# Optimization experiments

Hardware: AMD Instinct MI355X
Metric: run time of the kernel (lower is better)

Reference implementation:

```python
"""Hybrid bidirectional encoder block (1 layer), post-norm with DeepNorm residual scaling.

Inputs (see setup_inputs): x (BATCH, SEQ, D_MODEL) float32 plus per-layer parameters
stacked along a leading DEPTH axis. Output: (BATCH, SEQ, D_MODEL).

Per layer:
  z = x @ W_in  -> [pool input | lru input | lru gelu-gate | 2 merge-gate logits]
  branch A: multi-scale centred mean pooling (windows 2,4,8,16 over 4 channel groups,
            cumulative-sum form) minus identity, per-group linear map, per-channel scale
  branch B: centred width-4 depthwise conv -> bidirectional RG-LRU (separate gates/decay
            per direction, summed) -> * gelu(gate)
  m = sigmoid(gA) * (A @ W_pool_up) + sigmoid(gB) * (B @ W_lru_up);  mix = m @ W_out + b_out
  x = LN1(alpha * x + mix)
  x = LN2(alpha * x + squared-ReLU MLP(x))
"""
import jax, jax.numpy as jnp
from jax import lax

D_MODEL = 2048
BATCH = 2
SEQ = 4096
DEPTH = 1

POOL_WIDTH = D_MODEL
POOL_WINDOWS = (2, 4, 8, 16)
N_POOL_GROUPS = len(POOL_WINDOWS)
POOL_GROUP_WIDTH = POOL_WIDTH // N_POOL_GROUPS
LRU_WIDTH = D_MODEL
LRU_BLOCK = 256
N_LRU_HEADS = LRU_WIDTH // LRU_BLOCK
CONV_WIDTH = 4
LRU_C = 8.0
N_DIRS = 2
N_BRANCHES = 2
D_FF = 4 * D_MODEL
IN_WIDTH = POOL_WIDTH + 2 * LRU_WIDTH + N_BRANCHES * D_MODEL
DN_ALPHA = (2.0 * DEPTH) ** 0.25
DN_BETA = (8.0 * DEPTH) ** -0.25
LN_EPS = 1e-5


def layer_norm(x, g, b):
    xf = x.astype(jnp.float32)
    mu = jnp.mean(xf, axis=-1, keepdims=True)
    xc = xf - mu
    var = jnp.mean(xc * xc, axis=-1, keepdims=True)
    y = xc * lax.rsqrt(var + LN_EPS) * g.astype(jnp.float32) + b.astype(jnp.float32)
    return y.astype(x.dtype)


def multiscale_pool(u, pool_w, pool_scale):
    B, S, P = u.shape
    uf = u.astype(jnp.float32)
    csum = jnp.pad(jnp.cumsum(uf, axis=1), ((0, 0), (1, 0), (0, 0)))
    t = jnp.arange(S)
    outs = []
    for g, w in enumerate(POOL_WINDOWS):
        lo = jnp.clip(t - w // 2, 0, S)
        hi = jnp.clip(t + w // 2, 0, S)
        sl = slice(g * POOL_GROUP_WIDTH, (g + 1) * POOL_GROUP_WIDTH)
        c = csum[:, :, sl]
        mean = (c[:, hi] - c[:, lo]) / (hi - lo).astype(jnp.float32)[None, :, None]
        outs.append(mean - uf[:, :, sl])
    d = jnp.stack(outs, axis=2)
    y = jnp.einsum('bsgi,gio->bsgo', d, pool_w.astype(jnp.float32)).reshape(B, S, P)
    return (y * pool_scale.astype(jnp.float32)).astype(u.dtype)


def centred_depthwise_conv(u, w, b):
    S = u.shape[1]
    left = CONV_WIDTH // 2
    right = CONV_WIDTH - 1 - left
    up = jnp.pad(u, ((0, 0), (left, right), (0, 0)))
    y = b
    for k in range(CONV_WIDTH):
        y = y + up[:, k:k + S, :] * w[k]
    return y


def _lin_combine(p, q):
    a1, b1 = p
    a2, b2 = q
    return a1 * a2, a2 * b1 + b2


def rg_lru(xc, wa, ba, wx, bx, lam, reverse):
    B, S, R = xc.shape
    xf = xc.astype(jnp.float32)
    xh = xf.reshape(B, S, N_LRU_HEADS, LRU_BLOCK)
    r = jax.nn.sigmoid(jnp.einsum('bshi,hio->bsho', xh, wa.astype(jnp.float32)).reshape(B, S, R) + ba.astype(jnp.float32))
    i = jax.nn.sigmoid(jnp.einsum('bshi,hio->bsho', xh, wx.astype(jnp.float32)).reshape(B, S, R) + bx.astype(jnp.float32))
    log_a = -LRU_C * jax.nn.softplus(-lam.astype(jnp.float32)) * r
    a = jnp.exp(log_a)
    inp = jnp.sqrt(-jnp.expm1(2.0 * log_a)) * (i * xf)
    _, h = lax.associative_scan(_lin_combine, (a, inp), axis=1, reverse=reverse)
    return h


def hybrid_mixer(x, w_in, pool_w, pool_scale, conv_w, conv_b, lru_wa, lru_ba, lru_wx, lru_bx,
                 lru_lambda, w_pool_up, w_lru_up, w_out, b_out):
    B, S, D = x.shape
    z = jnp.einsum('bsd,de->bse', x, w_in)
    o1 = POOL_WIDTH
    o2 = o1 + LRU_WIDTH
    o3 = o2 + LRU_WIDTH
    u_pool, u_lru, u_gate, g_logits = z[..., :o1], z[..., o1:o2], z[..., o2:o3], z[..., o3:]
    y_pool = multiscale_pool(u_pool, pool_w, pool_scale)
    xc = centred_depthwise_conv(u_lru, conv_w, conv_b)
    h = (rg_lru(xc, lru_wa[0], lru_ba[0], lru_wx[0], lru_bx[0], lru_lambda[0], False)
         + rg_lru(xc, lru_wa[1], lru_ba[1], lru_wx[1], lru_bx[1], lru_lambda[1], True))
    y_lru = h.astype(x.dtype) * jax.nn.gelu(u_gate)
    g = jax.nn.sigmoid(g_logits.astype(jnp.float32)).astype(x.dtype).reshape(B, S, N_BRANCHES, D)
    m = (g[:, :, 0] * jnp.einsum('bsp,pd->bsd', y_pool, w_pool_up)
         + g[:, :, 1] * jnp.einsum('bsr,rd->bsd', y_lru, w_lru_up))
    return jnp.einsum('bsd,de->bse', m, w_out) + b_out


def sq_relu_mlp(x, w1, b1, w2, b2):
    hdn = jnp.square(jax.nn.relu(jnp.einsum('bsd,df->bsf', x, w1) + b1))
    return jnp.einsum('bsf,fd->bsd', hdn, w2) + b2


def setup_inputs(seed: int = 0) -> dict:
    key = jax.random.key(seed)
    ks = jax.random.split(key, 24)
    f32 = jnp.float32
    L, D, P, R = DEPTH, D_MODEL, POOL_WIDTH, LRU_WIDTH
    nrm = lambda k, shape, s: jax.random.normal(k, shape, f32) * s
    a_base = jax.random.uniform(ks[10], (L, N_DIRS, R), f32, minval=0.9, maxval=0.999)
    s = a_base ** (1.0 / LRU_C)
    lam = jnp.log(s) - jnp.log1p(-s)
    return {
        "x": nrm(ks[0], (BATCH, SEQ, D), 1.0),
        "w_in": nrm(ks[1], (L, D, IN_WIDTH), D ** -0.5),
        "pool_w": nrm(ks[2], (L, N_POOL_GROUPS, POOL_GROUP_WIDTH, POOL_GROUP_WIDTH), POOL_GROUP_WIDTH ** -0.5),
        "pool_scale": 1.0 + nrm(ks[3], (L, P), 0.1),
        "conv_w": nrm(ks[4], (L, CONV_WIDTH, R), CONV_WIDTH ** -0.5),
        "conv_b": nrm(ks[5], (L, R), 0.01),
        "lru_wa": nrm(ks[6], (L, N_DIRS, N_LRU_HEADS, LRU_BLOCK, LRU_BLOCK), LRU_BLOCK ** -0.5),
        "lru_ba": nrm(ks[7], (L, N_DIRS, R), 0.01),
        "lru_wx": nrm(ks[8], (L, N_DIRS, N_LRU_HEADS, LRU_BLOCK, LRU_BLOCK), LRU_BLOCK ** -0.5),
        "lru_bx": nrm(ks[9], (L, N_DIRS, R), 0.01),
        "lru_lambda": lam,
        "w_pool_up": nrm(ks[11], (L, P, D), DN_BETA * P ** -0.5),
        "w_lru_up": nrm(ks[12], (L, R, D), DN_BETA * R ** -0.5),
        "w_out": nrm(ks[13], (L, D, D), DN_BETA * D ** -0.5),
        "b_out": nrm(ks[14], (L, D), 0.01),
        "ln1_g": 1.0 + nrm(ks[15], (L, D), 0.1),
        "ln1_b": nrm(ks[16], (L, D), 0.01),
        "w_ff1": nrm(ks[17], (L, D, D_FF), D ** -0.5),
        "b_ff1": nrm(ks[18], (L, D_FF), 0.01),
        "w_ff2": nrm(ks[19], (L, D_FF, D), DN_BETA * D_FF ** -0.5),
        "b_ff2": nrm(ks[20], (L, D), 0.01),
        "ln2_g": 1.0 + nrm(ks[21], (L, D), 0.1),
        "ln2_b": nrm(ks[22], (L, D), 0.01),
    }


def reference(x, w_in, pool_w, pool_scale, conv_w, conv_b, lru_wa, lru_ba, lru_wx, lru_bx,
              lru_lambda, w_pool_up, w_lru_up, w_out, b_out, ln1_g, ln1_b,
              w_ff1, b_ff1, w_ff2, b_ff2, ln2_g, ln2_b):
    for l in range(DEPTH):
        mix = hybrid_mixer(x, w_in[l], pool_w[l], pool_scale[l], conv_w[l], conv_b[l],
                           lru_wa[l], lru_ba[l], lru_wx[l], lru_bx[l], lru_lambda[l],
                           w_pool_up[l], w_lru_up[l], w_out[l], b_out[l])
        x = layer_norm(DN_ALPHA * x + mix, ln1_g[l], ln1_b[l])
        ff = sq_relu_mlp(x, w_ff1[l], b_ff1[l], w_ff2[l], b_ff2[l])
        x = layer_norm(DN_ALPHA * x + ff, ln2_g[l], ln2_b[l])
    return x
```

## Files before the change

kernel.hip:

```cpp
#include <hip/hip_runtime.h>
#include <hip/hip_cooperative_groups.h>
#include <cstdio>
#include <cstdint>
namespace cg = cooperative_groups;

#ifndef MK_N_LAUNCHES
#define MK_N_LAUNCHES 1
#endif

namespace pg8 {
#define PG8_LAS __attribute__((address_space(3)))
typedef unsigned short bf16_t;
typedef short bf16x8 __attribute__((ext_vector_type(8)));
typedef float f32x4 __attribute__((ext_vector_type(4)));
typedef float f32x2 __attribute__((ext_vector_type(2)));
typedef unsigned u32x4 __attribute__((ext_vector_type(4)));
typedef unsigned u32x2 __attribute__((ext_vector_type(2)));
constexpr int BM = 256, BK = 64, HALF = 128, HTB = HALF * BK * 2, STAGE_BYTES = 8 * HTB, NXCD = 8, WGM = 8;

__host__ __device__ __forceinline__ int lds_byte(int r, int c) { const int st = (r >> 4) * 2 + (c >> 5), rr = r & 15, cc = c & 31, ob = rr * 64 + cc * 2; return st * 1024 + (ob ^ (((ob >> 9) & 1) << 5)); }
__host__ __device__ __forceinline__ void stage_rc(int b, int& R, int& C) { const int st = b / 1024, sb = b % 1024, swz = sb ^ (((sb >> 9) & 1) << 5); R = (st >> 1) * 16 + swz / 64; C = (st & 1) * 32 + (swz % 64) / 2; }
__host__ __device__ __forceinline__ int perm32(int rho) { const int n = rho >> 4, i = rho & 15; return 8 * (i >> 2) + 4 * n + (i & 3); }

struct Unit { int pm, pn; };
struct Gemm { const bf16_t* A; const bf16_t* Bt; int lda, ldb, nt, adiv, astride; };

struct StaticOrder {
    int nM, nN, nwg, G, c;
    __device__ void init(int nM_, int nN_, int G_, int c_) { nM = nM_; nN = nN_; nwg = nM * nN; G = G_; c = c_; }
    __device__ bool next(int i, Unit& u) const {
        const long L = (long)i * G + c; if (L >= nwg) return false;
        int wgid = (int)L; { const int q = nwg / NXCD, r = nwg % NXCD, xcd = wgid % NXCD, off = wgid / NXCD; wgid = (xcd < r ? xcd * (q + 1) : r * (q + 1) + (xcd - r) * q) + off; }
        const int nig = WGM * nN, gid = wgid / nig, fm = gid * WGM, gsz = (nM - fm) < WGM ? (nM - fm) : WGM;
        u.pm = fm + ((wgid % nig) % gsz); u.pn = (wgid % nig) / gsz; return true;
    }
};

__device__ __forceinline__ unsigned cvt_pk_bf16(float lo, float hi) { unsigned r; asm volatile("v_cvt_pk_bf16_f32 %0, %1, %2" : "=v"(r) : "v"(lo), "v"(hi)); return r; }
__device__ __forceinline__ float bf_lo(unsigned w) { return __builtin_bit_cast(float, w << 16); }
__device__ __forceinline__ float bf_hi(unsigned w) { return __builtin_bit_cast(float, w & 0xffff0000u); }
__device__ __forceinline__ float fsigmoid(float v) { return __builtin_amdgcn_rcpf(1.0f + __builtin_amdgcn_exp2f(-1.44269504f * v)); }
__device__ __forceinline__ float gelu_tanh(float v) { const float y = v * (1.0f + 0.044715f * v * v); return v * __builtin_amdgcn_rcpf(1.0f + __builtin_amdgcn_exp2f(-2.30220819f * y)); }
template <int CTRL> __device__ __forceinline__ float dpp(float old, float src) {
    return __builtin_bit_cast(float, __builtin_amdgcn_update_dpp(__builtin_bit_cast(int, old), __builtin_bit_cast(int, src), CTRL, 0xf, 0xf, false));
}
#define EPI_BAR() do { asm volatile("s_waitcnt lgkmcnt(0)" ::: "memory"); __builtin_amdgcn_s_barrier(); asm volatile("" ::: "memory"); } while (0)

typedef f32x4 Acc[2][2][4][2];
constexpr int MT = 8192, DM = 2048;

struct EpiZ {
    static constexpr bool PERM = true, MID = false;
    bf16_t* Z0;
    __device__ __forceinline__ void operator()(Acc& acc, const Unit& u, int wr, int wc, int fr, int fq, PG8_LAS unsigned char*) const {
        const int region = u.pn >> 3;
        bf16_t* base = Z0 + (size_t)region * ((size_t)MT * DM) + (size_t)(u.pm * BM + wr * 64 + fr) * DM + (u.pn & 7) * BM + wc * 32 + 8 * fq;
#pragma unroll
        for (int ai = 0; ai < 2; ++ai)
#pragma unroll
            for (int m = 0; m < 4; ++m) { bf16_t* rowp = base + (size_t)(ai * HALF + m * 16) * DM;
#pragma unroll
                for (int bj = 0; bj < 2; ++bj) { f32x4 v0 = acc[ai][bj][m][0], v1 = acc[ai][bj][m][1];
                    if (region == 2) {
#pragma unroll
                        for (int e = 0; e < 4; ++e) { v0[e] = gelu_tanh(v0[e]); v1[e] = gelu_tanh(v1[e]); }
                    } else if (region >= 3) {
#pragma unroll
                        for (int e = 0; e < 4; ++e) { v0[e] = fsigmoid(v0[e]); v1[e] = fsigmoid(v1[e]); }
                    }
                    u32x4 w; w.x = cvt_pk_bf16(v0[0], v0[1]); w.y = cvt_pk_bf16(v0[2], v0[3]); w.z = cvt_pk_bf16(v1[0], v1[1]); w.w = cvt_pk_bf16(v1[2], v1[3]);
                    *(u32x4*)(rowp + bj * HALF) = w; } }
    }
};
template <int MODE> struct EpiB {
    static constexpr bool PERM = true, MID = false;
    bf16_t* O; int ldc; const float* vec;
    __device__ __forceinline__ void operator()(Acc& acc, const Unit& u, int wr, int wc, int fr, int fq, PG8_LAS unsigned char*) const {
        const int col0 = u.pn * BM + wc * 32 + 8 * fq;
        f32x4 bv[2][2];
#pragma unroll
        for (int bj = 0; bj < 2; ++bj)
#pragma unroll
            for (int n = 0; n < 2; ++n) bv[bj][n] = *(const f32x4*)(vec + col0 + bj * HALF + 4 * n);
        bf16_t* base = O + (size_t)(u.pm * BM + wr * 64 + fr) * ldc + col0;
#pragma unroll
        for (int ai = 0; ai < 2; ++ai)
#pragma unroll
            for (int m = 0; m < 4; ++m) { bf16_t* rowp = base + (size_t)(ai * HALF + m * 16) * ldc;
#pragma unroll
                for (int bj = 0; bj < 2; ++bj) { f32x4 v0, v1;
                    if (MODE == 0) { v0 = acc[ai][bj][m][0] * bv[bj][0]; v1 = acc[ai][bj][m][1] * bv[bj][1]; }
                    else { v0 = acc[ai][bj][m][0] + bv[bj][0]; v1 = acc[ai][bj][m][1] + bv[bj][1];
#pragma unroll
                        for (int e = 0; e < 4; ++e) { const float a = fmaxf(v0[e], 0.f), b = fmaxf(v1[e], 0.f); v0[e] = a * a; v1[e] = b * b; } }
                    u32x4 w; w.x = cvt_pk_bf16(v0[0], v0[1]); w.y = cvt_pk_bf16(v0[2], v0[3]); w.z = cvt_pk_bf16(v1[0], v1[1]); w.w = cvt_pk_bf16(v1[2], v1[3]);
                    *(u32x4*)(rowp + bj * HALF) = w; } }
    }
};
struct EpiMerge {
    static constexpr bool PERM = true, MID = true;
    const bf16_t* GA; const bf16_t* GB; bf16_t* O;
    __device__ __forceinline__ void mid(Acc& acc, const Unit& u, int wr, int wc, int fr, int fq) const {
        const size_t off0 = (size_t)(u.pm * BM + wr * 64 + fr) * DM + u.pn * BM + wc * 32 + 8 * fq;
#pragma unroll
        for (int ai = 0; ai < 2; ++ai)
#pragma unroll
            for (int m = 0; m < 4; ++m) {
#pragma unroll
                for (int bj = 0; bj < 2; ++bj) { const size_t off = off0 + (size_t)(ai * HALF + m * 16) * DM + bj * HALF;
                    const u32x4 a = *(const u32x4*)(GA + off), b = *(const u32x4*)(GB + off);
                    f32x4 r0, r1;
                    r0[0] = bf_lo(a.x) * __builtin_amdgcn_rcpf(bf_lo(b.x)); r0[1] = bf_hi(a.x) * __builtin_amdgcn_rcpf(bf_hi(b.x));
                    r0[2] = bf_lo(a.y) * __builtin_amdgcn_rcpf(bf_lo(b.y)); r0[3] = bf_hi(a.y) * __builtin_amdgcn_rcpf(bf_hi(b.y));
                    r1[0] = bf_lo(a.z) * __builtin_amdgcn_rcpf(bf_lo(b.z)); r1[1] = bf_hi(a.z) * __builtin_amdgcn_rcpf(bf_hi(b.z));
                    r1[2] = bf_lo(a.w) * __builtin_amdgcn_rcpf(bf_lo(b.w)); r1[3] = bf_hi(a.w) * __builtin_amdgcn_rcpf(bf_hi(b.w));
                    acc[ai][bj][m][0] *= r0; acc[ai][bj][m][1] *= r1; }
                asm volatile("" ::: "memory"); }
    }
    __device__ __forceinline__ void operator()(Acc& acc, const Unit& u, int wr, int wc, int fr, int fq, PG8_LAS unsigned char*) const {
        const size_t off0 = (size_t)(u.pm * BM + wr * 64 + fr) * DM + u.pn * BM + wc * 32 + 8 * fq;
#pragma unroll
        for (int ai = 0; ai < 2; ++ai)
#pragma unroll
            for (int m = 0; m < 4; ++m) {
#pragma unroll
                for (int bj = 0; bj < 2; ++bj) { const size_t off = off0 + (size_t)(ai * HALF + m * 16) * DM + bj * HALF;
                    const u32x4 b = *(const u32x4*)(GB + off);
                    const f32x4 v0 = acc[ai][bj][m][0], v1 = acc[ai][bj][m][1];
                    u32x4 w; w.x = cvt_pk_bf16(v0[0] * bf_lo(b.x), v0[1] * bf_hi(b.x)); w.y = cvt_pk_bf16(v0[2] * bf_lo(b.y), v0[3] * bf_hi(b.y));
                    w.z = cvt_pk_bf16(v1[0] * bf_lo(b.z), v1[1] * bf_hi(b.z)); w.w = cvt_pk_bf16(v1[2] * bf_lo(b.w), v1[3] * bf_hi(b.w));
                    *(u32x4*)(O + off) = w; }
                asm volatile("" ::: "memory"); }
    }
};
struct EpiRes {
    static constexpr bool PERM = false, MID = false;
    const float* base; float* out; const float* bias; float alpha;
    __device__ __forceinline__ void operator()(Acc& acc, const Unit& u, int wr, int wc, int fr, int fq, PG8_LAS unsigned char*) const {
        const int col0 = u.pn * BM + wc * 32 + 4 * fq;
        f32x4 bv[2][2];
#pragma unroll
        for (int bj = 0; bj < 2; ++bj)
#pragma unroll
            for (int n = 0; n < 2; ++n) bv[bj][n] = *(const f32x4*)(bias + col0 + bj * HALF + n * 16);
        const size_t off0 = (size_t)(u.pm * BM + wr * 64 + fr) * DM + col0;
#pragma unroll
        for (int ai = 0; ai < 2; ++ai)
#pragma unroll
            for (int m = 0; m < 4; ++m) { const size_t off = off0 + (size_t)(ai * HALF + m * 16) * DM;
#pragma unroll
                for (int bj = 0; bj < 2; ++bj)
#pragma unroll
                    for (int n = 0; n < 2; ++n) { const f32x4 bs = *(const f32x4*)(base + off + bj * HALF + n * 16);
                        *(f32x4*)(out + off + bj * HALF + n * 16) = bs * alpha + acc[ai][bj][m][n] + bv[bj][n]; }
                asm volatile("" ::: "memory"); }
    }
};
#define GATE_SCAN(SHIFT, a, b) do { float ap_, bp_; \
    ap_ = dpp<SHIFT + 1>(1.0f, a); bp_ = dpp<SHIFT + 1>(0.0f, b); b = a * bp_ + b; a = a * ap_; \
    ap_ = dpp<SHIFT + 2>(1.0f, a); bp_ = dpp<SHIFT + 2>(0.0f, b); b = a * bp_ + b; a = a * ap_; \
    ap_ = dpp<SHIFT + 4>(1.0f, a); bp_ = dpp<SHIFT + 4>(0.0f, b); b = a * bp_ + b; a = a * ap_; \
    ap_ = dpp<SHIFT + 8>(1.0f, a); bp_ = dpp<SHIFT + 8>(0.0f, b); b = a * bp_ + b; a = a * ap_; } while (0)
template <int PASS> struct EpiGate {
    static constexpr bool PERM = false, MID = false;
    const bf16_t* XC; const bf16_t* GG; bf16_t* YY; const float* BA; const float* BX; const float* KC; f32x2* AGG;
    __device__ __forceinline__ void operator()(Acc& acc, const Unit& u, int wr, int wc, int fr, int fq, PG8_LAS unsigned char* ldsx) const {
        const int tid = (wr * 4 + wc) * 64 + fq * 16 + fr;
        const int chb = u.pn * 64, cl = wc * 16 + fq * 4, ch0 = chb + cl;
        PG8_LAS float* GS = (PG8_LAS float*)ldsx;
        if (PASS == 2) {
            const int s = tid >> 7, d = (tid >> 6) & 1, c = tid & 63;
            const int sg = u.pm * 4 + s, b0 = sg & ~63;
            const f32x2* ag = AGG + (size_t)d * DM + chb + c;
            float cy = 0.f;
            if (d == 0) { for (int p = b0; p < sg; ++p) { const f32x2 ah = ag[(size_t)p * (2 * DM)]; cy = ah.x * cy + ah.y; } }
            else { for (int p = b0 + 63; p > sg; --p) { const f32x2 ah = ag[(size_t)p * (2 * DM)]; cy = ah.x * cy + ah.y; } }
            GS[tid] = cy;
            EPI_BAR();
        }
        const unsigned rbase = (unsigned)((u.pm * BM + wr * 64 + fr) * DM + ch0);
#define GATE_ELEM(ai, d) do { \
            int cho_ = (d) * DM + ch0; asm volatile("" : "+v"(cho_)); \
            const f32x4 ba_ = *(const f32x4*)(BA + cho_), bx_ = *(const f32x4*)(BX + cho_), kc_ = *(const f32x4*)(KC + cho_); \
            _Pragma("unroll") for (int m = 0; m < 4; ++m) { \
                unsigned xoff = rbase + (unsigned)(((ai) * HALF + m * 16) * DM); asm volatile("" : "+v"(xoff)); \
                const u32x2 xw = *(const u32x2*)(XC + xoff); \
                f32x4 xv; xv[0] = bf_lo(xw.x); xv[1] = bf_hi(xw.x); xv[2] = bf_lo(xw.y); xv[3] = bf_hi(xw.y); \
                _Pragma("unroll") for (int e = 0; e < 4; ++e) { \
                    const float r = fsigmoid(acc[ai][d][m][0][e] + ba_[e]); \
                    const float ig = fsigmoid(acc[ai][d][m][1][e] + bx_[e]); \
                    const float a = __builtin_amdgcn_exp2f(kc_[e] * r); \
                    const float sq = __builtin_amdgcn_sqrtf(fmaxf(1.0f - a * a, 0.f)); \
                    acc[ai][d][m][0][e] = a; acc[ai][d][m][1][e] = sq * (ig * xv[e]); } \
                asm volatile("" ::: "memory"); __builtin_amdgcn_sched_barrier(0); } } while (0)
#pragma unroll
        for (int ai = 0; ai < 2; ++ai) {
            const int s = 2 * ai + wr;
            f32x4 cf = (f32x4){0.f, 0.f, 0.f, 0.f}, cb = cf, Af = (f32x4){1.f, 1.f, 1.f, 1.f}, Ab = Af;
            GATE_ELEM(ai, 0);
            if (PASS == 2) cf = *(const PG8_LAS f32x4*)(GS + (s * 2 + 0) * 64 + cl);
#pragma unroll
            for (int m = 0; m < 4; ++m) {
#pragma unroll
                for (int e = 0; e < 4; ++e) {
                    float a = acc[ai][0][m][0][e], b = acc[ai][0][m][1][e];
                    GATE_SCAN(0x110, a, b);
                    const float h = a * cf[e] + b;
                    acc[ai][0][m][1][e] = h; cf[e] = dpp<0x15F>(0.f, h);
                    if (PASS == 1) Af[e] *= dpp<0x15F>(0.f, a);
                }
                __builtin_amdgcn_sched_barrier(0);
            }
            GATE_ELEM(ai, 1);
            if (PASS == 2) cb = *(const PG8_LAS f32x4*)(GS + (s * 2 + 1) * 64 + cl);
#pragma unroll
            for (int m = 3; m >= 0; --m) {
                f32x4 hb;
#pragma unroll
                for (int e = 0; e < 4; ++e) {
                    float a = acc[ai][1][m][0][e], b = acc[ai][1][m][1][e];
                    GATE_SCAN(0x100, a, b);
                    const float h = a * cb[e] + b;
                    hb[e] = h; cb[e] = dpp<0x150>(0.f, h);
                    if (PASS == 1) Ab[e] *= dpp<0x150>(0.f, a);
                }
                if (PASS == 2) {
                    unsigned goff = rbase + (unsigned)((ai * HALF + m * 16) * DM); asm volatile("" : "+v"(goff));
                    const unsigned yoff = 2u * goff - (unsigned)ch0 + (unsigned)DM;
                    const u32x2 gw = *(const u32x2*)(GG + goff);
                    f32x4 gv; gv[0] = bf_lo(gw.x); gv[1] = bf_hi(gw.x); gv[2] = bf_lo(gw.y); gv[3] = bf_hi(gw.y);
                    const f32x4 y = (acc[ai][0][m][1] + hb) * gv;
                    u32x2 w; w.x = cvt_pk_bf16(y[0], y[1]); w.y = cvt_pk_bf16(y[2], y[3]);
                    *(u32x2*)(YY + yoff) = w;
                }
                asm volatile("" ::: "memory"); __builtin_amdgcn_sched_barrier(0);
            }
            if (PASS == 1) {
                f32x2* ag = AGG + (size_t)(u.pm * 4 + s) * (2 * DM) + ch0;
                if (fr == 15) { *(f32x4*)(ag) = (f32x4){Af[0], cf[0], Af[1], cf[1]}; *(f32x4*)(ag + 2) = (f32x4){Af[2], cf[2], Af[3], cf[3]}; }
                if (fr == 0) { *(f32x4*)(ag + DM) = (f32x4){Ab[0], cb[0], Ab[1], cb[1]}; *(f32x4*)(ag + DM + 2) = (f32x4){Ab[2], cb[2], Ab[3], cb[3]}; }
            }
        }
    }
};

template <class Epi>
__device__ __forceinline__ void gemm_phase(PG8_LAS unsigned char* lds, const Gemm g, const StaticOrder& S, const Epi& E) {
    const int tid = threadIdx.x, wid = __builtin_amdgcn_readfirstlane(tid >> 6), lane = tid & 63, wr = wid >> 2, wc = wid & 3, fr = lane & 15, fq = lane >> 4;
    const int nt = g.nt;
    unsigned voffA[2], voffB[2];
#pragma unroll
    for (int i = 0; i < 2; ++i) { int R, C; stage_rc(tid * 16 + i * 8192, R, C); const int Rb = Epi::PERM ? ((R & ~31) + perm32(R & 31)) : R;
        voffA[i] = (unsigned)(R * g.lda + C) * 2u; voffB[i] = (unsigned)(Rb * g.ldb + C) * 2u; }
    const size_t kstep = (size_t)(BK * 2);
    const size_t hstepA = (size_t)HALF * g.lda * 2, hstepB = (size_t)HALF * g.ldb * 2;
    const unsigned ldsw = (unsigned)wid * 1024u;
    const int aoff = lds_byte(wr * 64 + fr, fq * 8), boff = lds_byte(wc * 32 + fr, fq * 8);
    PG8_LAS unsigned char* ldsx = lds + STAGE_BYTES;
#define PG8_UA(u) ((const char*)g.A + ((size_t)(u).pm * BM * g.lda + (size_t)((u).pn / g.adiv) * g.astride) * 2)
#define PG8_UB(u) ((const char*)g.Bt + (size_t)(u).pn * BM * g.ldb * 2)
#define PG8_SA(b, h) (((b) * 2 + (h)) * HTB)
#define PG8_SB(b, h) ((4 + (b) * 2 + (h)) * HTB)
#define PG8_STAGE(bufoff, gbase, voff) do { _Pragma("unroll") for (int _i = 0; _i < 2; ++_i) \
        __builtin_amdgcn_global_load_lds((const unsigned*)((const char*)(gbase) + (voff)[_i]), (PG8_LAS unsigned*)(lds + (bufoff) + ldsw + _i * 8192), 16, 0, 0); } while (0)
#define PG8_LDA(dst, b, h) do { _Pragma("unroll") for (int m = 0; m < 4; ++m) _Pragma("unroll") for (int k = 0; k < 2; ++k) dst[m][k] = *(const PG8_LAS bf16x8*)(lds + PG8_SA(b, h) + aoff + m * 2048 + k * 1024); } while (0)
#define PG8_LDB(dst, b, h) do { _Pragma("unroll") for (int n = 0; n < 2; ++n) _Pragma("unroll") for (int k = 0; k < 2; ++k) dst[n][k] = *(const PG8_LAS bf16x8*)(lds + PG8_SB(b, h) + boff + n * 2048 + k * 1024); } while (0)
#define PG8_MMA(ai, bj, At, Bt) do { __builtin_amdgcn_s_setprio(1); _Pragma("unroll") for (int m = 0; m < 4; ++m) _Pragma("unroll") for (int n = 0; n < 2; ++n) _Pragma("unroll") for (int k = 0; k < 2; ++k) \
        acc[ai][bj][m][n] = __builtin_amdgcn_mfma_f32_16x16x32_bf16(Bt[n][k], At[m][k], acc[ai][bj][m][n], 0, 0, 0); __builtin_amdgcn_s_setprio(0); } while (0)
#define PG8_WAIT_V(n) asm volatile("s_waitcnt vmcnt(" #n ")" ::: "memory")
#define PG8_WAIT_L(n) asm volatile("s_waitcnt lgkmcnt(" #n ")" ::: "memory")
#define PG8_BAR __builtin_amdgcn_s_barrier()
#define PG8_SCHED __builtin_amdgcn_sched_barrier(0)
    Unit cur, nxt; int ui = 0;
    if (!S.next(0, cur)) return;
    Acc acc;
#pragma unroll
    for (int a = 0; a < 2; ++a)
#pragma unroll
        for (int b = 0; b < 2; ++b)
#pragma unroll
            for (int m = 0; m < 4; ++m)
#pragma unroll
                for (int n = 0; n < 2; ++n) acc[a][b][m][n] = (f32x4){0.f, 0.f, 0.f, 0.f};
    bf16x8 At[4][2], B0[2][2], B1[2][2];
    const char* cA = PG8_UA(cur); const char* cB = PG8_UB(cur);
    PG8_STAGE(PG8_SB(0, 0), cB, voffB); PG8_STAGE(PG8_SB(0, 1), cB + hstepB, voffB); PG8_STAGE(PG8_SA(0, 0), cA, voffA); PG8_STAGE(PG8_SA(0, 1), cA + hstepA, voffA);
    if (wr == 1) PG8_BAR;
    PG8_WAIT_V(2); PG8_BAR;
    PG8_STAGE(PG8_SB(1, 0), cB + kstep, voffB); PG8_STAGE(PG8_SA(1, 0), cA + kstep, voffA); PG8_STAGE(PG8_SB(1, 1), cB + hstepB + kstep, voffB);
    PG8_WAIT_V(6); PG8_BAR;
    for (;;) {
        const bool has_next = S.next(ui + 1, nxt);
        const char* nA = has_next ? PG8_UA(nxt) : cA; const char* nB = has_next ? PG8_UB(nxt) : cB;
        for (int t = 0; t < nt; t += 2) {
            if constexpr (Epi::MID) { if (t == (nt >> 1)) { int fr_ = fr, fq_ = fq; asm volatile("" : "+v"(fr_), "+v"(fq_)); E.mid(acc, cur, wr, wc, fr_, fq_); } }
            const bool last = (t == nt - 2);
            const char* a1 = cA + (size_t)(t + 1) * kstep;
            const char* a2 = last ? nA : cA + (size_t)(t + 2) * kstep; const char* b2 = last ? nB : cB + (size_t)(t + 2) * kstep;
            const char* a3 = a2 + kstep; const char* b3 = b2 + kstep;
            PG8_LDB(B0, 0, 0); PG8_LDB(B1, 0, 1); PG8_SCHED; PG8_LDA(At, 0, 0); PG8_STAGE(PG8_SA(1, 1), a1 + hstepA, voffA);
            PG8_WAIT_V(8); PG8_WAIT_L(0); PG8_BAR; PG8_MMA(0, 0, At, B0); PG8_MMA(0, 1, At, B1); PG8_BAR; PG8_SCHED;
            PG8_LDA(At, 0, 1); PG8_STAGE(PG8_SB(0, 0), b2, voffB); PG8_STAGE(PG8_SB(0, 1), b2 + hstepB, voffB); PG8_STAGE(PG8_SA(0, 0), a2, voffA);
            PG8_WAIT_V(8); PG8_WAIT_L(0); PG8_BAR; PG8_MMA(1, 0, At, B0); PG8_MMA(1, 1, At, B1); PG8_BAR; PG8_SCHED;
            PG8_LDB(B0, 1, 0); PG8_LDB(B1, 1, 1); PG8_SCHED; PG8_LDA(At, 1, 0); PG8_STAGE(PG8_SA(0, 1), a2 + hstepA, voffA);
            PG8_WAIT_V(8); PG8_WAIT_L(0); PG8_BAR; PG8_MMA(0, 0, At, B0); PG8_MMA(0, 1, At, B1); PG8_BAR; PG8_SCHED;
            PG8_LDA(At, 1, 1); PG8_STAGE(PG8_SB(1, 0), b3, voffB); PG8_STAGE(PG8_SB(1, 1), b3 + hstepB, voffB); PG8_STAGE(PG8_SA(1, 0), a3, voffA);
            PG8_WAIT_V(8); PG8_WAIT_L(0); PG8_BAR; PG8_MMA(1, 0, At, B0); PG8_MMA(1, 1, At, B1); PG8_BAR; PG8_SCHED;
        }
        if (wr == 0) PG8_BAR;
        asm volatile("" ::: "memory"); __builtin_amdgcn_sched_barrier(0);
        { int fr_ = fr, fq_ = fq; asm volatile("" : "+v"(fr_), "+v"(fq_)); E(acc, cur, wr, wc, fr_, fq_, ldsx); }
        if (!has_next) break;
#pragma unroll
        for (int a = 0; a < 2; ++a)
#pragma unroll
            for (int b = 0; b < 2; ++b)
#pragma unroll
                for (int m = 0; m < 4; ++m)
#pragma unroll
                    for (int n = 0; n < 2; ++n) acc[a][b][m][n] = (f32x4){0.f, 0.f, 0.f, 0.f};
        cur = nxt; cA = nA; cB = nB; ++ui;
        if (wr == 1) PG8_BAR;
    }
    PG8_WAIT_V(0);
    PG8_BAR;
#undef PG8_UA
#undef PG8_UB
#undef PG8_SA
#undef PG8_SB
#undef PG8_STAGE
#undef PG8_LDA
#undef PG8_LDB
#undef PG8_MMA
#undef PG8_WAIT_V
#undef PG8_WAIT_L
#undef PG8_BAR
#undef PG8_SCHED
}
}

using pg8::bf16_t; using pg8::f32x4; using pg8::f32x2; using pg8::u32x4; using pg8::u32x2;
#define LAS __attribute__((address_space(3)))
constexpr int MT = 8192, DM = 2048, SEQ = 4096, NIN = 10240, FF = 8192;
constexpr float DN_ALPHA = 1.189207115002721f, LN_EPS = 1e-5f;
constexpr size_t MiB = 1u << 20;
constexpr size_t WS_KC = 0, WS_AGG = 296 * MiB;
constexpr size_t WS_WIN = 2 * MiB, WS_XB = 42 * MiB, WS_POOLT = 74 * MiB, WS_WG = 76 * MiB, WS_WUP = 80 * MiB, WS_WOUT = 96 * MiB;
constexpr size_t WS_Z = 104 * MiB;
constexpr size_t WS_UP = WS_Z, WS_UL = WS_Z + 32 * MiB, WS_GG = WS_Z + 64 * MiB, WS_GA = WS_Z + 96 * MiB, WS_GB = WS_Z + 128 * MiB;
constexpr size_t WS_D = 264 * MiB, WS_XC = 34 * MiB, WS_W1 = 2 * MiB;
constexpr size_t WS_YY = 104 * MiB, WS_MB = 264 * MiB, WS_V1 = 168 * MiB;
constexpr size_t WS_X1 = 232 * MiB, WS_X1B = 34 * MiB, WS_W2 = 66 * MiB, WS_H = 104 * MiB, WS_V2 = 2 * MiB;
constexpr size_t WS_END = 320 * MiB;
constexpr int LDS_BYTES = 147456;
constexpr int NPHASE = 11;

__device__ __forceinline__ float wave_sum(float v) {
#pragma unroll
    for (int o = 1; o < 64; o <<= 1) v += __shfl_xor(v, o);
    return v;
}
__device__ __forceinline__ void transpose_item(const float* S, int lds_, bf16_t* Dst, int ldd, int k0, int n0, int mode, int dgoff, LAS float* scr, int lane) {
    {
        const int kr = lane >> 4, nc = (lane & 15) * 4;
        const float* sp = S + (size_t)(k0 + kr) * lds_ + n0 + nc;
#pragma unroll
        for (int i = 0; i < 16; ++i) { const f32x4 v = *(const f32x4*)(sp + (size_t)(4 * i) * lds_); LAS float* d = scr + (4 * i + kr) * 65 + nc; d[0] = v[0]; d[1] = v[1]; d[2] = v[2]; d[3] = v[3]; }
    }
    asm volatile("s_waitcnt lgkmcnt(0)" ::: "memory");
#pragma unroll
    for (int j = 0; j < 8; ++j) {
        const int q = j * 64 + lane, n = q >> 3, c = q & 7;
        const LAS float* s = scr + (8 * c) * 65 + n;
        u32x4 o; o.x = pg8::cvt_pk_bf16(s[0], s[65]); o.y = pg8::cvt_pk_bf16(s[130], s[195]); o.z = pg8::cvt_pk_bf16(s[260], s[325]); o.w = pg8::cvt_pk_bf16(s[390], s[455]);
        const int nn = n0 + n;
        const int row = mode == 0 ? nn : ((nn >> 6) * 256 + dgoff + ((nn & 63) >> 4) * 32 + (nn & 15));
        *(u32x4*)(Dst + (size_t)row * ldd + k0 + 8 * c) = o;
    }
    asm volatile("s_waitcnt lgkmcnt(0)" ::: "memory");
}
__device__ __forceinline__ void transpose_matrix(const float* S, int K, int N, bf16_t* Dst, int ldd, int it, LAS float* scr, int lane) {
    const int nblk = N >> 6, kb = it / nblk, nb = it % nblk;
    transpose_item(S, N, Dst, ldd, kb * 64, nb * 64, 0, 0, scr, lane);
}

struct Args {
    const float *x, *w_in, *pool_w, *pool_scale, *conv_w, *conv_b, *lru_wa, *lru_ba, *lru_wx, *lru_bx, *lru_lambda, *w_pool_up, *w_lru_up, *w_out, *b_out,
        *ln1_g, *ln1_b, *w_ff1, *b_ff1, *w_ff2, *b_ff2, *ln2_g, *ln2_b;
    float* out; unsigned char* ws; int ph_lo, ph_hi;
};

__device__ __forceinline__ void ln_rows(const float* V, const float* g, const float* b, float* outf, bf16_t* outb, int gw, int NGW, int lane) {
    for (int row = gw; row < MT; row += NGW) {
        const f32x4* vr = (const f32x4*)(V + (size_t)row * DM) + lane;
        f32x4 v[8]; float s = 0.f;
#pragma unroll
        for (int j = 0; j < 8; ++j) { v[j] = vr[64 * j]; s += (v[j][0] + v[j][1]) + (v[j][2] + v[j][3]); }
        const float mean = wave_sum(s) * (1.f / DM); float s2 = 0.f;
#pragma unroll
        for (int j = 0; j < 8; ++j) { v[j] = v[j] - mean; s2 += (v[j][0] * v[j][0] + v[j][1] * v[j][1]) + (v[j][2] * v[j][2] + v[j][3] * v[j][3]); }
        const float rstd = 1.0f / sqrtf(wave_sum(s2) * (1.f / DM) + LN_EPS);
#pragma unroll
        for (int j = 0; j < 8; ++j) {
            const f32x4 gg = *((const f32x4*)g + lane + 64 * j), bb = *((const f32x4*)b + lane + 64 * j);
            const f32x4 y = v[j] * rstd * gg + bb;
            *((f32x4*)(outf + (size_t)row * DM) + lane + 64 * j) = y;
            if (outb) { u32x2 w; w.x = pg8::cvt_pk_bf16(y[0], y[1]); w.y = pg8::cvt_pk_bf16(y[2], y[3]); *((u32x2*)(outb + (size_t)row * DM) + lane + 64 * j) = w; }
        }
    }
}

__global__ void __launch_bounds__(512, 2) fwd_kernel(Args a) {
    extern __shared__ __attribute__((aligned(16))) unsigned char lds_raw[];
    LAS unsigned char* lds = (LAS unsigned char*)lds_raw;
    const int G = gridDim.x, bx = blockIdx.x;
#define THREAD_IDS() int tid = threadIdx.x; asm volatile("" : "+v"(tid)); const int lane = tid & 63, wave = __builtin_amdgcn_readfirstlane(tid >> 6); \
    const int gw = bx * 8 + wave, NGW = G * 8, gt = bx * 512 + tid, NT = G * 512; LAS float* scr = (LAS float*)(lds + wave * 16640); (void)lane; (void)gw; (void)NGW; (void)gt; (void)NT; (void)scr
    unsigned char* ws = a.ws;
    bf16_t* WinT = (bf16_t*)(ws + WS_WIN); bf16_t* XB = (bf16_t*)(ws + WS_XB); bf16_t* PoolT = (bf16_t*)(ws + WS_POOLT); bf16_t* WgT = (bf16_t*)(ws + WS_WG);
    bf16_t* WupT = (bf16_t*)(ws + WS_WUP); bf16_t* WoutT = (bf16_t*)(ws + WS_WOUT); bf16_t* W1T = (bf16_t*)(ws + WS_W1); bf16_t* W2T = (bf16_t*)(ws + WS_W2);
    bf16_t* Z0 = (bf16_t*)(ws + WS_Z); bf16_t* UP = (bf16_t*)(ws + WS_UP); bf16_t* UL = (bf16_t*)(ws + WS_UL); bf16_t* GGb = (bf16_t*)(ws + WS_GG);
    bf16_t* GAb = (bf16_t*)(ws + WS_GA); bf16_t* GBb = (bf16_t*)(ws + WS_GB);
    bf16_t* Db = (bf16_t*)(ws + WS_D); bf16_t* XCb = (bf16_t*)(ws + WS_XC); bf16_t* YY = (bf16_t*)(ws + WS_YY); bf16_t* Mb = (bf16_t*)(ws + WS_MB);
    float* V1 = (float*)(ws + WS_V1); float* X1 = (float*)(ws + WS_X1); bf16_t* X1B = (bf16_t*)(ws + WS_X1B); bf16_t* Hb = (bf16_t*)(ws + WS_H); float* V2 = (float*)(ws + WS_V2);
    float* KC = (float*)(ws + WS_KC); f32x2* AGG = (f32x2*)(ws + WS_AGG);
    const int lo = a.ph_lo, hi = a.ph_hi;
#ifndef PH_MASK
#define PH_MASK 0x7ff
#endif
#define IN(k) (((PH_MASK >> (k)) & 1) && lo <= (k) && (k) < hi)
#define SEAM(k) do { if (IN(k) && IN((k) + 1)) cg::this_grid().sync(); } while (0)

    if (IN(0)) {
        THREAD_IDS();
        constexpr int I_IN = 32 * 160, I_POOL = 4 * 64, I_G = 32 * 16, I_UP = 1024, I_OUT = 1024;
        constexpr int NITEMS = I_IN + I_POOL + I_G + 2 * I_UP + I_OUT;
        for (int it = gw; it < NITEMS; it += NGW) {
            int r = it;
            if (r < I_IN) { transpose_matrix(a.w_in, DM, NIN, WinT, DM, r, scr, lane); continue; } r -= I_IN;
            if (r < I_POOL) { const int g = r >> 6; transpose_matrix(a.pool_w + (size_t)g * 512 * 512, 512, 512, PoolT + (size_t)g * 512 * 512, 512, r & 63, scr, lane); continue; } r -= I_POOL;
            if (r < I_G) { const int mat = r >> 4, sub = r & 15, h = mat & 7, gate = (mat >> 3) & 1, dir = mat >> 4;
                const float* S = (gate ? a.lru_wx : a.lru_wa) + (size_t)(dir * 8 + h) * 256 * 256;
                transpose_item(S, 256, WgT + (size_t)h * 4 * 256 * 256, 256, (sub >> 2) * 64, (sub & 3) * 64, 1, 128 * dir + 16 * gate, scr, lane); continue; } r -= I_G;
            if (r < I_UP) { transpose_matrix(a.w_pool_up, DM, DM, WupT, 2 * DM, r, scr, lane); continue; } r -= I_UP;
            if (r < I_UP) { transpose_matrix(a.w_lru_up, DM, DM, WupT + DM, 2 * DM, r, scr, lane); continue; } r -= I_UP;
            transpose_matrix(a.w_out, DM, DM, WoutT, DM, r, scr, lane);
        }
        for (int i = gt; i < MT * DM / 8; i += NT) {
            const f32x4 v0 = *((const f32x4*)a.x + 2 * (size_t)i), v1 = *((const f32x4*)a.x + 2 * (size_t)i + 1);
            u32x4 w; w.x = pg8::cvt_pk_bf16(v0[0], v0[1]); w.y = pg8::cvt_pk_bf16(v0[2], v0[3]); w.z = pg8::cvt_pk_bf16(v1[0], v1[1]); w.w = pg8::cvt_pk_bf16(v1[2], v1[3]);
            *((u32x4*)XB + i) = w;
        }
        if (gt < 2 * DM) KC[gt] = -8.0f * 1.44269504f * log1pf(expf(-a.lru_lambda[gt]));
    }
    SEAM(0);
    if (IN(1)) {
        pg8::Gemm g{XB, WinT, DM, DM, DM / 64, 1, 0}; pg8::StaticOrder S; S.init(32, NIN / 256, G, bx);
        pg8::EpiZ E{Z0};
        pg8::gemm_phase<pg8::EpiZ>(lds, g, S, E);
    }
    SEAM(1);
    if (IN(2)) {
        THREAD_IDS();
        for (int item = gt; item < 512 * 512; item += NT) {
            const int chunk = item & 511, run = item >> 9;
            const int row0 = run * 16, t0 = row0 & (SEQ - 1), rowb = row0 - t0;
            if (chunk < 256) {
                const int c0 = chunk * 8, h = 1 << (chunk >> 6);
                const bf16_t* U = UP + (size_t)rowb * DM + c0;
                float sum[8];
#pragma unroll
                for (int e = 0; e < 8; ++e) sum[e] = 0.f;
                for (int s = t0 - h; s < t0 + h; ++s) if (s >= 0 && s < SEQ) { const u32x4 w = *(const u32x4*)(U + (size_t)s * DM);
                    sum[0] += pg8::bf_lo(w.x); sum[1] += pg8::bf_hi(w.x); sum[2] += pg8::bf_lo(w.y); sum[3] += pg8::bf_hi(w.y); sum[4] += pg8::bf_lo(w.z); sum[5] += pg8::bf_hi(w.z); sum[6] += pg8::bf_lo(w.w); sum[7] += pg8::bf_hi(w.w); }
                for (int i = 0; i < 16; ++i) {
                    const int t = t0 + i; const int lo_ = t - h < 0 ? 0 : t - h, hi_ = t + h > SEQ ? SEQ : t + h;
                    const float inv = 1.0f / (float)(hi_ - lo_);
                    const u32x4 w = *(const u32x4*)(U + (size_t)t * DM);
                    u32x4 o;
                    o.x = pg8::cvt_pk_bf16(sum[0] * inv - pg8::bf_lo(w.x), sum[1] * inv - pg8::bf_hi(w.x)); o.y = pg8::cvt_pk_bf16(sum[2] * inv - pg8::bf_lo(w.y), sum[3] * inv - pg8::bf_hi(w.y));
                    o.z = pg8::cvt_pk_bf16(sum[4] * inv - pg8::bf_lo(w.z), sum[5] * inv - pg8::bf_hi(w.z)); o.w = pg8::cvt_pk_bf16(sum[6] * inv - pg8::bf_lo(w.w), sum[7] * inv - pg8::bf_hi(w.w));
                    *(u32x4*)(Db + (size_t)(rowb + t) * DM + c0) = o;
                    if (t + h < SEQ) { const u32x4 q = *(const u32x4*)(U + (size_t)(t + h) * DM);
                        sum[0] += pg8::bf_lo(q.x); sum[1] += pg8::bf_hi(q.x); sum[2] += pg8::bf_lo(q.y); sum[3] += pg8::bf_hi(q.y); sum[4] += pg8::bf_lo(q.z); sum[5] += pg8::bf_hi(q.z); sum[6] += pg8::bf_lo(q.w); sum[7] += pg8::bf_hi(q.w); }
                    if (t - h >= 0) { const u32x4 q = *(const u32x4*)(U + (size_t)(t - h) * DM);
                        sum[0] -= pg8::bf_lo(q.x); sum[1] -= pg8::bf_hi(q.x); sum[2] -= pg8::bf_lo(q.y); sum[3] -= pg8::bf_hi(q.y); sum[4] -= pg8::bf_lo(q.z); sum[5] -= pg8::bf_hi(q.z); sum[6] -= pg8::bf_lo(q.w); sum[7] -= pg8::bf_hi(q.w); }
                }
            } else {
                const int c0 = (chunk - 256) * 8;
                const bf16_t* U = UL + (size_t)rowb * DM + c0;
                f32x4 w0[4], w1[4];
#pragma unroll
                for (int k = 0; k < 4; ++k) { w0[k] = *(const f32x4*)(a.conv_w + k * DM + c0); w1[k] = *(const f32x4*)(a.conv_w + k * DM + c0 + 4); }
                const f32x4 b0 = *(const f32x4*)(a.conv_b + c0), b1 = *(const f32x4*)(a.conv_b + c0 + 4);
                const u32x4 zz = (u32x4){0u, 0u, 0u, 0u};
                u32x4 r0 = (t0 - 2 >= 0) ? *(const u32x4*)(U + (size_t)(t0 - 2) * DM) : zz;
                u32x4 r1 = (t0 - 1 >= 0) ? *(const u32x4*)(U + (size_t)(t0 - 1) * DM) : zz;
                u32x4 r2 = *(const u32x4*)(U + (size_t)t0 * DM);
                for (int i = 0; i < 16; ++i) {
                    const int t = t0 + i;
                    const u32x4 r3 = (t + 1 < SEQ) ? *(const u32x4*)(U + (size_t)(t + 1) * DM) : zz;
                    f32x4 y0 = b0, y1 = b1;
#define CONV_TAP(rk, k) do { y0 += (f32x4){pg8::bf_lo(rk.x), pg8::bf_hi(rk.x), pg8::bf_lo(rk.y), pg8::bf_hi(rk.y)} * w0[k]; y1 += (f32x4){pg8::bf_lo(rk.z), pg8::bf_hi(rk.z), pg8::bf_lo(rk.w), pg8::bf_hi(rk.w)} * w1[k]; } while (0)
                    CONV_TAP(r0, 0); CONV_TAP(r1, 1); CONV_TAP(r2, 2); CONV_TAP(r3, 3);
#undef CONV_TAP
                    u32x4 o; o.x = pg8::cvt_pk_bf16(y0[0], y0[1]); o.y = pg8::cvt_pk_bf16(y0[2], y0[3]); o.z = pg8::cvt_pk_bf16(y1[0], y1[1]); o.w = pg8::cvt_pk_bf16(y1[2], y1[3]);
                    *(u32x4*)(XCb + (size_t)(rowb + t) * DM + c0) = o;
                    r0 = r1; r1 = r2; r2 = r3;
                }
            }
        }
        for (int it = gw; it < 32 * 128; it += NGW) transpose_matrix(a.w_ff1, DM, FF, W1T, DM, it, scr, lane);
    }
    SEAM(2);
    if (IN(3)) {
        { pg8::Gemm g{Db, PoolT, DM, 512, 8, 2, 512}; pg8::StaticOrder S; S.init(32, 8, G, bx);
          pg8::EpiB<0> E{YY, 2 * DM, a.pool_scale};
          pg8::gemm_phase<pg8::EpiB<0>>(lds, g, S, E); }
        { pg8::Gemm g{XCb, WgT, DM, 256, 4, 4, 256}; pg8::StaticOrder S; S.init(32, 32, G, bx);
          pg8::EpiGate<1> E{XCb, GGb, YY, a.lru_ba, a.lru_bx, KC, AGG};
          pg8::gemm_phase<pg8::EpiGate<1>>(lds, g, S, E); }
    }
    SEAM(3);
    if (IN(4)) {
        pg8::Gemm g{XCb, WgT, DM, 256, 4, 4, 256}; pg8::StaticOrder S; S.init(32, 32, G, bx);
        pg8::EpiGate<2> E{XCb, GGb, YY, a.lru_ba, a.lru_bx, KC, AGG};
        pg8::gemm_phase<pg8::EpiGate<2>>(lds, g, S, E);
    }
    SEAM(4);
    if (IN(5)) {
        pg8::Gemm g{YY, WupT, 2 * DM, 2 * DM, 2 * DM / 64, 1, 0}; pg8::StaticOrder S; S.init(32, 8, G, bx);
        pg8::EpiMerge E{GAb, GBb, Mb};
        pg8::gemm_phase<pg8::EpiMerge>(lds, g, S, E);
    }
    SEAM(5);
    if (IN(6)) {
        pg8::Gemm g{Mb, WoutT, DM, DM, DM / 64, 1, 0}; pg8::StaticOrder S; S.init(32, 8, G, bx);
        pg8::EpiRes E{a.x, V1, a.b_out, DN_ALPHA};
        pg8::gemm_phase<pg8::EpiRes>(lds, g, S, E);
    }
    SEAM(6);
    if (IN(7)) {
        THREAD_IDS();
        ln_rows(V1, a.ln1_g, a.ln1_b, X1, X1B, gw, NGW, lane);
        for (int it = gw; it < 128 * 32; it += NGW) transpose_matrix(a.w_ff2, FF, DM, W2T, FF, it, scr, lane);
    }
    SEAM(7);
    if (IN(8)) {
        pg8::Gemm g{X1B, W1T, DM, DM, DM / 64, 1, 0}; pg8::StaticOrder S; S.init(32, FF / 256, G, bx);
        pg8::EpiB<1> E{Hb, FF, a.b_ff1};
        pg8::gemm_phase<pg8::EpiB<1>>(lds, g, S, E);
    }
    SEAM(8);
    if (IN(9)) {
        pg8::Gemm g{Hb, W2T, FF, FF, FF / 64, 1, 0}; pg8::StaticOrder S; S.init(32, 8, G, bx);
        pg8::EpiRes E{X1, V2, a.b_ff2, DN_ALPHA};
        pg8::gemm_phase<pg8::EpiRes>(lds, g, S, E);
    }
    SEAM(9);
    if (IN(10)) { THREAD_IDS(); ln_rows(V2, a.ln2_g, a.ln2_b, a.out, nullptr, gw, NGW, lane); }
#undef IN
#undef SEAM
}

extern "C" void kernel_launch(void* const* d_in, const int* in_sizes, int n_in, void* d_out, int out_size, void* d_ws, size_t ws_size, hipStream_t stream) {
    static int grid = 0;
    if (grid == 0) {
        if (n_in != 23 || in_sizes[0] != MT * DM || out_size != MT * DM || ws_size < WS_END) { fprintf(stderr, "kernel_launch: unexpected shapes (n_in %d, ws %zu)\n", n_in, ws_size); grid = -1; return; }
        int dev = 0, cus = 0, per_cu = 0;
        hipGetDevice(&dev); hipDeviceGetAttribute(&cus, hipDeviceAttributeMultiprocessorCount, dev);
        if (hipFuncSetAttribute((const void*)fwd_kernel, hipFuncAttributeMaxDynamicSharedMemorySize, LDS_BYTES) != hipSuccess) { fprintf(stderr, "kernel_launch: hipFuncSetAttribute failed\n"); grid = -1; return; }
        hipOccupancyMaxActiveBlocksPerMultiprocessor(&per_cu, (const void*)fwd_kernel, 512, LDS_BYTES);
        (void)hipGetLastError();
        if (per_cu < 1) per_cu = 1;
        grid = cus * per_cu;
        if (grid > 256) grid = 256;
    }
    if (grid < 0) return;
    Args a{};
    const float** ap = (const float**)&a;
    for (int i = 0; i < 23; ++i) ap[i] = (const float*)d_in[i];
    a.out = (float*)d_out; a.ws = (unsigned char*)d_ws;
#if MK_N_LAUNCHES == 1
    a.ph_lo = 0; a.ph_hi = NPHASE;
    void* args[] = {&a};
    hipError_t e = hipLaunchCooperativeKernel((const void*)fwd_kernel, dim3(grid), dim3(512), args, LDS_BYTES, stream);
    if (e != hipSuccess) fprintf(stderr, "cooperative launch failed: %s (grid %d)\n", hipGetErrorString(e), grid);
#else
    for (int p = 0; p < NPHASE; ++p) { a.ph_lo = p; a.ph_hi = p + 1; hipLaunchKernelGGL(fwd_kernel, dim3(grid), dim3(512), LDS_BYTES, stream, a); }
#endif
}
```

Baseline: 1.579 ms.

## Replace cooperative grid sync with hierarchical per-XCD atomic barrier

Result: faster. 1.369 ms (-13.3%).

```diff
diff --git a/kernel.hip b/kernel.hip
--- a/kernel.hip
+++ b/kernel.hip
@@ -344,6 +344,7 @@
 constexpr int MT = 8192, DM = 2048, SEQ = 4096, NIN = 10240, FF = 8192;
 constexpr float DN_ALPHA = 1.189207115002721f, LN_EPS = 1e-5f;
 constexpr size_t MiB = 1u << 20;
+constexpr size_t WS_BAR = 65536, WS_BAR_BYTES = 16384;
 constexpr size_t WS_KC = 0, WS_AGG = 296 * MiB;
 constexpr size_t WS_WIN = 2 * MiB, WS_XB = 42 * MiB, WS_POOLT = 74 * MiB, WS_WG = 76 * MiB, WS_WUP = 80 * MiB, WS_WOUT = 96 * MiB;
 constexpr size_t WS_Z = 104 * MiB;
@@ -352,8 +353,70 @@
 constexpr size_t WS_YY = 104 * MiB, WS_MB = 264 * MiB, WS_V1 = 168 * MiB;
 constexpr size_t WS_X1 = 232 * MiB, WS_X1B = 34 * MiB, WS_W2 = 66 * MiB, WS_H = 104 * MiB, WS_V2 = 2 * MiB;
 constexpr size_t WS_END = 320 * MiB;
-constexpr int LDS_BYTES = 147456;
+constexpr int LDS_BYTES = 147456, LDS_MISC = 131072 + 12288;
 constexpr int NPHASE = 11;
+
+
+#define XB_TMO      128
+#define XB_XCNT(j)  (256  + 64 * (j))
+#define XB_XSUB(j)  (1280 + 64 * (j))
+#define XB_XGEN(j)  (2304 + 64 * (j))
+#define XB_TOP      3328
+#define XB_TOPGEN   3392
+#define XCD_BAR_WORDS 3456
+#define XB_SPIN_CAP (1u << 18)
+__device__ __forceinline__ unsigned xb_ld(unsigned* p)              { return __hip_atomic_load(p, __ATOMIC_RELAXED, __HIP_MEMORY_SCOPE_AGENT); }
+__device__ __forceinline__ unsigned xb_add(unsigned* p, unsigned v) { return __hip_atomic_fetch_add(p, v, __ATOMIC_RELAXED, __HIP_MEMORY_SCOPE_AGENT); }
+__device__ __forceinline__ unsigned xb_xcc_id() { return (unsigned)__builtin_amdgcn_s_getreg((3 << 11) | 20) & 0xFu; }
+#define XB_SPIN(cond, bar) do { unsigned _sp = 0; while (cond) { __builtin_amdgcn_s_sleep(1); \
+    if ((++_sp & 255u) == 0u) { if (xb_ld(&(bar)[XB_TMO])) break; if (_sp > XB_SPIN_CAP) { atomicAdd(&(bar)[XB_TMO], 1u); break; } } } } while (0)
+struct XcdBarrier { unsigned* bar; unsigned x; volatile LAS unsigned* st; };
+__device__ __forceinline__ XcdBarrier xcd_barrier_post(unsigned* bar, volatile LAS unsigned* st) {
+    XcdBarrier b; b.bar = bar; b.x = xb_xcc_id(); b.st = st;
+    if (threadIdx.x == 0) (void)xb_add(&bar[XB_XCNT(b.x)], 1u);
+    return b;
+}
+__device__ __forceinline__ void xcd_barrier_complete(unsigned* bar, unsigned x, unsigned& nloc, unsigned& nx) {
+    const unsigned G = gridDim.x * gridDim.y * gridDim.z;
+    unsigned sum, cnt, mine, sp = 0u;
+    for (;;) {
+        sum = 0u; cnt = 0u; mine = 0u;
+#pragma unroll
+        for (unsigned j = 0; j < 16; ++j) { const unsigned c = xb_ld(&bar[XB_XCNT(j)]); sum += c; cnt += (c > 0u) ? 1u : 0u; mine = (j == x) ? c : mine; }
+        if (sum == G) break;
+        __builtin_amdgcn_s_sleep(1);
+        if ((++sp & 255u) == 0u) { if (xb_ld(&bar[XB_TMO])) break; if (sp > XB_SPIN_CAP) { atomicAdd(&bar[XB_TMO], 1u); break; } }
+    }
+    nloc = mine > 0u ? mine : 1u; nx = cnt > 0u ? cnt : 1u;
+}
+__device__ __forceinline__ void xcd_barrier(const XcdBarrier& b) {
+    asm volatile("s_waitcnt vmcnt(0)" ::: "memory");
+    __syncthreads();
+    if (threadIdx.x == 0) {
+        unsigned* bar = b.bar;
+        __builtin_amdgcn_s_waitcnt(0);
+        unsigned nloc = b.st[0], nx = b.st[1];
+        if (nloc == 0u) { xcd_barrier_complete(bar, b.x, nloc, nx); b.st[0] = nloc; b.st[1] = nx; }
+        const unsigned old = xb_add(&bar[XB_XSUB(b.x)], 1u);
+        const unsigned gen = old / nloc;
+        if (old + 1u == (gen + 1u) * nloc) {
+            __builtin_amdgcn_fence(__ATOMIC_RELEASE, "agent");
+            asm volatile("s_waitcnt vmcnt(0)" ::: "memory");
+            const unsigned og = xb_add(&bar[XB_TOP], 1u);
+            const unsigned tg = og / nx;
+            if (og + 1u == (tg + 1u) * nx) xb_add(&bar[XB_TOPGEN], 1u);
+            else XB_SPIN(xb_ld(&bar[XB_TOPGEN]) == tg, bar);
+            __builtin_amdgcn_fence(__ATOMIC_ACQUIRE, "agent");
+            xb_add(&bar[XB_XGEN(b.x)], 1u);
+            asm volatile("s_waitcnt vmcnt(0)" ::: "memory");
+        } else {
+            XB_SPIN(xb_ld(&bar[XB_XGEN(b.x)]) == gen, bar);
+            __builtin_amdgcn_fence(__ATOMIC_ACQUIRE, "agent");
+            asm volatile("s_waitcnt vmcnt(0)" ::: "memory");
+        }
+    }
+    __syncthreads();
+}
 
 __device__ __forceinline__ float wave_sum(float v) {
 #pragma unroll
@@ -425,11 +488,16 @@
     float* V1 = (float*)(ws + WS_V1); float* X1 = (float*)(ws + WS_X1); bf16_t* X1B = (bf16_t*)(ws + WS_X1B); bf16_t* Hb = (bf16_t*)(ws + WS_H); float* V2 = (float*)(ws + WS_V2);
     float* KC = (float*)(ws + WS_KC); f32x2* AGG = (f32x2*)(ws + WS_AGG);
     const int lo = a.ph_lo, hi = a.ph_hi;
+    if (lo < 0) cg::this_grid().sync();
+    volatile LAS unsigned* misc = (volatile LAS unsigned*)(lds + LDS_MISC);
+    if (threadIdx.x < 2) misc[threadIdx.x] = 0u;
+    __syncthreads();
+    const XcdBarrier gbar = xcd_barrier_post((unsigned*)(ws + WS_BAR), misc);
 #ifndef PH_MASK
 #define PH_MASK 0x7ff
 #endif
 #define IN(k) (((PH_MASK >> (k)) & 1) && lo <= (k) && (k) < hi)
-#define SEAM(k) do { if (IN(k) && IN((k) + 1)) cg::this_grid().sync(); } while (0)
+#define SEAM(k) do { if (IN(k) && IN((k) + 1)) xcd_barrier(gbar); } while (0)
 
     if (IN(0)) {
         THREAD_IDS();
@@ -577,6 +645,7 @@
         if (grid > 256) grid = 256;
     }
     if (grid < 0) return;
+    if (hipMemsetAsync((char*)d_ws + WS_BAR, 0, WS_BAR_BYTES, stream) != hipSuccess) { fprintf(stderr, "kernel_launch: memset failed\n"); return; }
     Args a{};
     const float** ap = (const float**)&a;
     for (int i = 0; i < 23; ++i) ap[i] = (const float*)d_in[i];
```
